# Kernel optimization log

Hardware: AMD Instinct MI355X
Metric: run time of the kernel (lower is better)

Reference implementation:

```python
"""Hybrid decoder layer: parallel differential-attention and HGRN2 branches merged by sigmoid gates, then a squared-ReLU MLP.

Inputs:
  x          (BATCH, SEQ, D_MODEL) float32  residual stream
  c          (BATCH, D_MODEL) float32       per-sequence conditioning vector
  positions  (BATCH, SEQ) int32             absolute token positions (used by partial rotary)
  + learned parameters (leading DEPTH axis = per layer)
Output:
  (BATCH, SEQ, D_MODEL) float32
"""
import math
import jax, jax.numpy as jnp
from jax import lax
import numpy as np

D_MODEL = 1024
BATCH = 4
SEQ = 8192
DEPTH = 1

ATT_HEADS = 8
ATT_QK_DIM = 64
ATT_V_DIM = 2 * ATT_QK_DIM
ATT_QK_WIDTH = ATT_HEADS * 2 * ATT_QK_DIM
ATT_V_WIDTH = ATT_HEADS * ATT_V_DIM
REC_HEADS = 8
REC_K_DIM = 128
REC_V_DIM = 128
REC_F_WIDTH = REC_HEADS * REC_K_DIM
REC_V_WIDTH = REC_HEADS * REC_V_DIM
REC_CHUNK = 64
D_FF = 4 * D_MODEL
ROPE_THETA = 500000.0
ROPE_DIM = ATT_QK_DIM // 4
Q_BLOCK = 128
EPS = 1e-6
N_ADA = 6
IN_WIDTHS = (ATT_QK_WIDTH, ATT_QK_WIDTH, ATT_V_WIDTH,
             REC_F_WIDTH, REC_F_WIDTH, REC_V_WIDTH, REC_V_WIDTH,
             D_MODEL, D_MODEL)
IN_WIDTH = sum(IN_WIDTHS)


def rmsnorm(x, w):
    xf = x.astype(jnp.float32)
    y = xf * lax.rsqrt(jnp.mean(xf * xf, axis=-1, keepdims=True) + EPS)
    return (y * w.astype(jnp.float32)).astype(x.dtype)


def lambda_init_fn(layer_idx):
    return 0.8 - 0.6 * math.exp(-0.3 * layer_idx)


def rope_partial(t, cos, sin):
    half = ROPE_DIM // 2
    t1, t2, rest = t[..., :half], t[..., half:ROPE_DIM], t[..., ROPE_DIM:]
    cos = cos.astype(t.dtype)
    sin = sin.astype(t.dtype)
    return jnp.concatenate([t1 * cos - t2 * sin, t2 * cos + t1 * sin, rest], axis=-1)


def diff_attention(q, k, v, lam):
    B, S = q.shape[0], q.shape[1]
    nb = S // Q_BLOCK
    qb = q.reshape(B, nb, Q_BLOCK, ATT_HEADS, 2, ATT_QK_DIM).transpose(1, 0, 2, 3, 4, 5)
    key_idx = jnp.arange(S)
    scale = ATT_QK_DIM ** -0.5

    def block(args):
        qi, i = args
        s = jnp.einsum('bqhmd,bkhmd->bhmqk', qi, k).astype(jnp.float32) * scale
        q_idx = i * Q_BLOCK + jnp.arange(Q_BLOCK)
        mask = key_idx[None, :] <= q_idx[:, None]
        p = jax.nn.softmax(jnp.where(mask, s, -jnp.inf), axis=-1)
        a = (p[:, :, 0] - lam * p[:, :, 1]).astype(v.dtype)
        return jnp.einsum('bhqk,bkhe->bqhe', a, v)

    o = lax.map(block, (qb, jnp.arange(nb)))
    return o.transpose(1, 0, 2, 3, 4).reshape(B, S, ATT_HEADS, ATT_V_DIM)


def hgrn2_chunkwise(q, k, v, log_f):
    B, S = q.shape[0], q.shape[1]
    nc = S // REC_CHUNK

    def to_chunks(t):
        return t.astype(jnp.float32).reshape(B, nc, REC_CHUNK, REC_HEADS, t.shape[-1]).transpose(1, 0, 3, 2, 4)

    causal = jnp.tril(jnp.ones((REC_CHUNK, REC_CHUNK), dtype=bool))

    def step(state, inp):
        qc, kc, vc, gc = inp
        b = jnp.cumsum(gc, axis=2)
        rel = jnp.where(causal[:, :, None], b[:, :, :, None, :] - b[:, :, None, :, :], -jnp.inf)
        scores = jnp.einsum('bhtk,bhsk,bhtsk->bhts', qc, kc, jnp.exp(rel))
        o = (jnp.einsum('bhts,bhsv->bhtv', scores, vc)
             + jnp.einsum('bhtk,bhkv->bhtv', qc * jnp.exp(b), state))
        b_last = b[:, :, -1:, :]
        state = (jnp.exp(b_last[:, :, 0, :, None]) * state
                 + jnp.einsum('bhsk,bhsv->bhkv', kc * jnp.exp(b_last - b), vc))
        return state, o

    s0 = jnp.zeros((B, REC_HEADS, REC_K_DIM, REC_V_DIM), jnp.float32)
    _, o = lax.scan(step, s0, (to_chunks(q), to_chunks(k), to_chunks(v), to_chunks(log_f)))
    return o.transpose(1, 0, 3, 2, 4).reshape(B, S, REC_HEADS, REC_V_DIM)


def setup_inputs(seed: int = 0) -> dict:
    key = jax.random.key(seed)
    ks = jax.random.split(key, 24)
    nrm = jax.random.normal
    f32 = jnp.float32

    def gain(k, shape):
        return 1.0 + 0.02 * nrm(k, shape, f32)

    offsets = jax.random.randint(ks[2], (BATCH, 1), 0, 4096, dtype=jnp.int32)
    positions = offsets + jnp.arange(SEQ, dtype=jnp.int32)[None, :]
    return {
        "x": nrm(ks[0], (BATCH, SEQ, D_MODEL), f32),
        "c": nrm(ks[1], (BATCH, D_MODEL), f32),
        "positions": positions,
        "w_ada": nrm(ks[3], (DEPTH, D_MODEL, N_ADA * D_MODEL), f32) * D_MODEL ** -0.5,
        "b_ada": 0.02 * nrm(ks[4], (DEPTH, N_ADA * D_MODEL), f32),
        "norm_mix": gain(ks[5], (DEPTH, D_MODEL)),
        "w_in": nrm(ks[6], (DEPTH, D_MODEL, IN_WIDTH), f32) * D_MODEL ** -0.5,
        "lam_q1": 0.1 * nrm(ks[7], (DEPTH, ATT_QK_DIM), f32),
        "lam_k1": 0.1 * nrm(ks[8], (DEPTH, ATT_QK_DIM), f32),
        "lam_q2": 0.1 * nrm(ks[9], (DEPTH, ATT_QK_DIM), f32),
        "lam_k2": 0.1 * nrm(ks[10], (DEPTH, ATT_QK_DIM), f32),
        "subln_w": gain(ks[11], (DEPTH, ATT_V_DIM)),
        "lb_logits": 0.5 * nrm(ks[12], (DEPTH + 1, REC_F_WIDTH), f32),
        "rec_norm_w": gain(ks[13], (DEPTH, REC_V_DIM)),
        "w_proj_att": nrm(ks[14], (DEPTH, ATT_V_WIDTH, D_MODEL), f32) * ATT_V_WIDTH ** -0.5,
        "w_proj_rec": nrm(ks[15], (DEPTH, REC_V_WIDTH, D_MODEL), f32) * REC_V_WIDTH ** -0.5,
        "w_out": nrm(ks[16], (DEPTH, D_MODEL, D_MODEL), f32) * D_MODEL ** -0.5,
        "norm_mlp": gain(ks[17], (DEPTH, D_MODEL)),
        "w_mlp_in": nrm(ks[18], (DEPTH, D_MODEL, D_FF), f32) * D_MODEL ** -0.5,
        "w_mlp_out": nrm(ks[19], (DEPTH, D_FF, D_MODEL), f32) * D_FF ** -0.5,
        "norm_final": gain(ks[20], (D_MODEL,)),
    }


def reference(x, c, positions, w_ada, b_ada, norm_mix, w_in, lam_q1, lam_k1, lam_q2, lam_k2,
              subln_w, lb_logits, rec_norm_w, w_proj_att, w_proj_rec, w_out, norm_mlp,
              w_mlp_in, w_mlp_out, norm_final):
    B, S, _ = x.shape
    f32 = jnp.float32
    split_points = np.cumsum(IN_WIDTHS)[:-1].tolist()

    inv_freq = ROPE_THETA ** (-jnp.arange(0, ROPE_DIM, 2, dtype=f32) / ROPE_DIM)
    ang = positions.astype(f32)[..., None] * inv_freq
    cos = jnp.cos(ang)[:, :, None, None, :]
    sin = jnp.sin(ang)[:, :, None, None, :]

    lb_p = jax.nn.softmax(lb_logits.astype(f32), axis=0)
    lb_cum = jnp.cumsum(lb_p, axis=0) - lb_p[0]

    cond = jax.nn.silu(c)
    for l in range(DEPTH):
        ada = cond @ w_ada[l] + b_ada[l]
        sh_m, sc_m, g_m, sh_f, sc_f, g_f = [a[:, None, :] for a in jnp.split(ada, N_ADA, axis=-1)]

        h = rmsnorm(x, norm_mix[l]) * (1.0 + sc_m) + sh_m
        proj = h @ w_in[l]
        q, k, v, rq, rf, ri, rg, ga, gr = jnp.split(proj, split_points, axis=-1)

        lam_init = lambda_init_fn(l)
        lam = (jnp.exp(jnp.sum(lam_q1[l].astype(f32) * lam_k1[l].astype(f32)))
               - jnp.exp(jnp.sum(lam_q2[l].astype(f32) * lam_k2[l].astype(f32))) + lam_init)
        qa = rope_partial(q.reshape(B, S, ATT_HEADS, 2, ATT_QK_DIM), cos, sin)
        ka = rope_partial(k.reshape(B, S, ATT_HEADS, 2, ATT_QK_DIM), cos, sin)
        va = v.reshape(B, S, ATT_HEADS, ATT_V_DIM)
        o_a = diff_attention(qa, ka, va, lam)
        o_a = (rmsnorm(o_a, subln_w[l]) * (1.0 - lam_init)).reshape(B, S, ATT_V_WIDTH)

        lb = lb_cum[l + 1]
        f = lb + (1.0 - lb) * jax.nn.sigmoid(rf.astype(f32))
        heads_k = lambda t: t.reshape(B, S, REC_HEADS, REC_K_DIM)
        o_r = hgrn2_chunkwise(heads_k(rq), heads_k(1.0 - f), ri.reshape(B, S, REC_HEADS, REC_V_DIM),
                              heads_k(jnp.log(f)))
        o_r = o_r.astype(x.dtype)
        o_r = (rmsnorm(o_r, rec_norm_w[l]) * jax.nn.silu(rg.reshape(B, S, REC_HEADS, REC_V_DIM))
               ).reshape(B, S, REC_V_WIDTH)

        y = jax.nn.sigmoid(ga) * (o_a @ w_proj_att[l]) + jax.nn.sigmoid(gr) * (o_r @ w_proj_rec[l])
        x = x + g_m * (y @ w_out[l])

        h = rmsnorm(x, norm_mlp[l]) * (1.0 + sc_f) + sh_f
        u = jnp.square(jax.nn.relu(h @ w_mlp_in[l]))
        x = x + g_f * (u @ w_mlp_out[l])

    return rmsnorm(x, norm_final)
```

## Files before the change

kernel.hip:

```cpp
#include <hip/hip_runtime.h>
#include <hip/hip_cooperative_groups.h>
#include <cstdio>
#include <cstdint>
namespace cg = cooperative_groups;
__device__ __forceinline__ int fresh_tid() { int t = threadIdx.x; asm volatile("" : "+v"(t)); return t; }
namespace pg8 {
#define PG8_LAS __attribute__((address_space(3)))
typedef unsigned short bf16_t;
typedef short bf16x8 __attribute__((ext_vector_type(8)));
typedef float f32x4 __attribute__((ext_vector_type(4)));
typedef unsigned u32x4 __attribute__((ext_vector_type(4)));
constexpr int BM = 256, BK = 64, HALF = 128, HTB = HALF * BK * 2  , STAGE_BYTES = 8 * HTB, NXCD = 8, WGM = 8;

__host__ __device__ __forceinline__ int lds_byte(int r, int c) { const int st = (r >> 4) * 2 + (c >> 5), rr = r & 15, cc = c & 31, ob = rr * 64 + cc * 2; return st * 1024 + (ob ^ (((ob >> 9) & 1) << 5)); }
__host__ __device__ __forceinline__ void stage_rc(int b, int& R, int& C) { const int st = b / 1024, sb = b % 1024, swz = sb ^ (((sb >> 9) & 1) << 5); R = (st >> 1) * 16 + swz / 64; C = (st & 1) * 32 + (swz % 64) / 2; }
__host__ __device__ __forceinline__ int perm32(int rho) { const int n = rho >> 4, i = rho & 15; return 8 * (i >> 2) + 4 * n + (i & 3); }

struct Unit { int pm, pn; };
struct Gemm { const bf16_t* A; const bf16_t* Bt; int M, N, K; };

struct StaticOrder {
    int nM, nN, nwg, G, c;
    __host__ __device__ void init(int M, int N, int G_, int c_) { nM = M / BM; nN = N / BM; nwg = nM * nN; G = G_; c = c_; }
    __host__ __device__ bool next(int i, Unit& u) const {
// ... 557 lines not shown
__device__ __forceinline__ XcdBarrier xcd_barrier_post(unsigned* bar, volatile LAS unsigned* st) {
    XcdBarrier b; b.bar = bar; b.x = xb_xcc_id(); b.st = st;
    if (threadIdx.x == 0) (void)xb_add(&bar[XB_XCNT(b.x)], 1u);
    return b;
}
__device__ __forceinline__ void xcd_barrier_complete(unsigned* bar, unsigned x, unsigned& nloc, unsigned& nx) {
    const unsigned G = gridDim.x * gridDim.y * gridDim.z;
    unsigned sum, cnt, mine, sp = 0u;
    for (;;) {
        sum = 0u; cnt = 0u; mine = 0u;
#pragma unroll
        for (unsigned j = 0; j < 16; ++j) { const unsigned c = xb_ld(&bar[XB_XCNT(j)]); sum += c; cnt += (c > 0u) ? 1u : 0u; mine = (j == x) ? c : mine; }
        if (sum == G) break;
        __builtin_amdgcn_s_sleep(1);
        if ((++sp & 255u) == 0u) { if (xb_ld(&bar[XB_TMO])) break; if (sp > XB_SPIN_CAP) { atomicAdd(&bar[XB_TMO], 1u); break; } }
    }
    nloc = mine > 0u ? mine : 1u; nx = cnt > 0u ? cnt : 1u;
}

__device__ __forceinline__ void xcd_barrier(const XcdBarrier& b) {
    asm volatile("s_waitcnt vmcnt(0)" ::: "memory");
    __syncthreads();
    if (threadIdx.x == 0) {
        unsigned* bar = b.bar;
        __builtin_amdgcn_s_waitcnt(0);
        unsigned nloc = b.st[0], nx = b.st[1];
        if (nloc == 0u) { xcd_barrier_complete(bar, b.x, nloc, nx); b.st[0] = nloc; b.st[1] = nx; }
        const unsigned old = xb_add(&bar[XB_XSUB(b.x)], 1u);
        const unsigned gen = old / nloc;
        if (old + 1u == (gen + 1u) * nloc) {
            __builtin_amdgcn_fence(__ATOMIC_RELEASE, "agent");
            asm volatile("s_waitcnt vmcnt(0)" ::: "memory");
            const unsigned og = xb_add(&bar[XB_TOP], 1u);
            const unsigned tg = og / nx;
            if (og + 1u == (tg + 1u) * nx) xb_add(&bar[XB_TOPGEN], 1u);
            else XB_SPIN(xb_ld(&bar[XB_TOPGEN]) == tg, bar);
            __builtin_amdgcn_fence(__ATOMIC_ACQUIRE, "agent");
            xb_add(&bar[XB_XGEN(b.x)], 1u);
            asm volatile("s_waitcnt vmcnt(0)" ::: "memory");
        } else {
            XB_SPIN(xb_ld(&bar[XB_XGEN(b.x)]) == gen, bar);
            __builtin_amdgcn_fence(__ATOMIC_ACQUIRE, "agent");
            asm volatile("s_waitcnt vmcnt(0)" ::: "memory");
        }
    }
    __syncthreads();
}

constexpr int HG_G = 0, HG_TOT = 33792, HG_QP = 35840, HG_KP = 53248, HG_QPP = 70656, HG_VT = 88064, HG_PP = 106496, HG_RED = 115712;
constexpr int GST = 132;
__device__ __forceinline__ int crow(int r, int hi) { return (r & 3) + 8 * (r >> 2) + 4 * hi; }

__device__ __forceinline__ void hg_gates(LAS unsigned char* lds, const bf16* RF, size_t tile_off, const float* lbl, int h, int tid, float (&kk)[2][8]) {
    const int r0 = tid >> 4, c8 = (tid & 15) * 8;
    LAS float* G = (LAS float*)(lds + HG_G); LAS float* TOT = (LAS float*)(lds + HG_TOT);
    float lb[8];
#pragma unroll
    for (int i = 0; i < 8; ++i) { const int c = h * 128 + c8 + i; lb[i] = 1.0f / (1.0f + __expf(lbl[c] - lbl[1024 + c])); }
#pragma unroll
    for (int p = 0; p < 2; ++p) {
        const int r = r0 + 32 * p;
        const v4u w = *(const v4u*)(RF + tile_off + (size_t)r * 1024 + c8);
        float x[8] = {bflo(w.x), bfhi(w.x), bflo(w.y), bfhi(w.y), bflo(w.z), bfhi(w.z), bflo(w.w), bfhi(w.w)};
        float g[8];
#pragma unroll
        for (int i = 0; i < 8; ++i) { const float sg = 1.0f / (1.0f + __expf(-x[i])); const float f = lb[i] + (1.0f - lb[i]) * sg; g[i] = __logf(f); kk[p][i] = (1.0f - lb[i]) * (1.0f - sg); }
        *(LAS f32x4*)(G + r * GST + c8) = (f32x4){g[0], g[1], g[2], g[3]};
        *(LAS f32x4*)(G + r * GST + c8 + 4) = (f32x4){g[4], g[5], g[6], g[7]};
    }
    __syncthreads();
    {
        const int k = tid & 127, seg = tid >> 7; float v[16];
#pragma unroll
        for (int i = 0; i < 16; ++i) v[i] = G[(seg * 16 + i) * GST + k];
#pragma unroll
        for (int i = 1; i < 16; ++i) v[i] += v[i - 1];
        TOT[seg * 128 + k] = v[15];
        __syncthreads();
        float off = 0.f;
#pragma unroll
        for (int s = 0; s < 3; ++s) if (s < seg) off += TOT[s * 128 + k];
#pragma unroll
        for (int i = 0; i < 16; ++i) G[(seg * 16 + i) * GST + k] = v[i] + off;
    }
    __syncthreads();
}
__device__ __forceinline__ void ld8(const LAS float* p, float (&o)[8]) { const f32x4 a = *(const LAS f32x4*)p, b = *(const LAS f32x4*)(p + 4); o[0] = a[0]; o[1] = a[1]; o[2] = a[2]; o[3] = a[3]; o[4] = b[0]; o[5] = b[1]; o[6] = b[2]; o[7] = b[3]; }
__device__ __forceinline__ bf16x8 ldsfrag(const LAS unsigned char* p) { return *(const LAS bf16x8*)p; }

__device__ __forceinline__ void hg_unit_state(LAS unsigned char* lds, const bf16* RF, const bf16* RI, const float* lbl, bf16* Ust, float* dec, int unit, int tid) {
    const int bl = unit >> 10, h = (unit >> 7) & 7, c = unit & 127;
    const size_t tile_off = ((size_t)bl * SEQ + (size_t)c * 64) * 1024 + h * 128;
    const int r0 = tid >> 4, c8 = (tid & 15) * 8, lane = tid & 63, wid = tid >> 6, r32 = lane & 31, hi = lane >> 5;
    v4u vv[2];
#pragma unroll
    for (int p = 0; p < 2; ++p) vv[p] = *(const v4u*)(RI + tile_off + (size_t)(r0 + 32 * p) * 1024 + c8);
    float kk[2][8];
    hg_gates(lds, RF, tile_off, lbl, h, tid, kk);
    const LAS float* G = (const LAS float*)(lds + HG_G);
    LAS bf16* KT = (LAS bf16*)(lds + HG_KP); LAS bf16* VT = (LAS bf16*)(lds + HG_VT);
    float bl8[8]; ld8(G + 63 * GST + c8, bl8);
#pragma unroll
    for (int p = 0; p < 2; ++p) {
        const int r = r0 + 32 * p; float b8[8]; ld8(G + r * GST + c8, b8);
        const unsigned vw[4] = {vv[p].x, vv[p].y, vv[p].z, vv[p].w};
#pragma unroll
        for (int i = 0; i < 8; ++i) {
            KT[(c8 + i) * 72 + r] = (bf16)f2bf(kk[p][i] * __expf(bl8[i] - b8[i]));
            VT[(c8 + i) * 72 + r] = (bf16)((i & 1) ? (vw[i >> 1] >> 16) : (vw[i >> 1] & 0xffffu));
        }
    }
    if (tid < 128) dec[(size_t)unit * 128 + tid] = __expf(G[63 * GST + tid]);
    __syncthreads();
    const int jb = wid >> 1, kb0 = (wid & 1) * 2;
    f32x16 a0 = {}, a1 = {};
#pragma unroll
    for (int ks = 0; ks < 4; ++ks) {
        const bf16x8 av = ldsfrag(lds + HG_VT + ((jb * 32 + r32) * 72 + ks * 16 + hi * 8) * 2);
        const bf16x8 b0 = ldsfrag(lds + HG_KP + ((kb0 * 32 + r32) * 72 + ks * 16 + hi * 8) * 2);
        const bf16x8 b1 = ldsfrag(lds + HG_KP + (((kb0 + 1) * 32 + r32) * 72 + ks * 16 + hi * 8) * 2);
        a0 = __builtin_amdgcn_mfma_f32_32x32x16_bf16(av, b0, a0, 0, 0, 0);
        a1 = __builtin_amdgcn_mfma_f32_32x32x16_bf16(av, b1, a1, 0, 0, 0);
    }
    bf16* up = Ust + (size_t)unit * 16384;
#pragma unroll
    for (int r = 0; r < 16; ++r) { const int j = jb * 32 + crow(r, hi);
        up[j * 128 + kb0 * 32 + r32] = (bf16)f2bf(a0[r]); up[j * 128 + (kb0 + 1) * 32 + r32] = (bf16)f2bf(a1[r]); }
    __syncthreads();
}

__device__ __forceinline__ void hg_unit_out(LAS unsigned char* lds, bf16* RQ, const bf16* RF, const bf16* RI, const bf16* RG, const float* lbl, const float* rnw,
                                            const bf16* Sin, int unit, int tid) {
    const int bl = unit >> 10, h = (unit >> 7) & 7, c = unit & 127;
    const size_t tile_off = ((size_t)bl * SEQ + (size_t)c * 64) * 1024 + h * 128;
    const int r0 = tid >> 4, c8 = (tid & 15) * 8, lane = tid & 63, wid = tid >> 6, r32 = lane & 31, hi = lane >> 5;
    v4u vv[2], qq[2];
#pragma unroll
    for (int p = 0; p < 2; ++p) { vv[p] = *(const v4u*)(RI + tile_off + (size_t)(r0 + 32 * p) * 1024 + c8); qq[p] = *(const v4u*)(RQ + tile_off + (size_t)(r0 + 32 * p) * 1024 + c8); }
    const int tb = wid & 1, jb = wid >> 1;
    v4u sf[8];
    { const bf16* sp = Sin + (size_t)unit * 16384 + (size_t)(jb * 32 + r32) * 128 + hi * 8;
#pragma unroll
      for (int ks = 0; ks < 8; ++ks) sf[ks] = *(const v4u*)(sp + ks * 16); }
    float kk[2][8];
    hg_gates(lds, RF, tile_off, lbl, h, tid, kk);
    const LAS float* G = (const LAS float*)(lds + HG_G);
    LAS bf16* VT = (LAS bf16*)(lds + HG_VT);
    float bm8[8]; ld8(G + 31 * GST + c8, bm8);
#pragma unroll
    for (int p = 0; p < 2; ++p) {
        const int r = r0 + 32 * p; float b8[8]; ld8(G + r * GST + c8, b8);
        const unsigned vw[4] = {vv[p].x, vv[p].y, vv[p].z, vv[p].w};
        const float q8[8] = {bflo(qq[p].x), bfhi(qq[p].x), bflo(qq[p].y), bfhi(qq[p].y), bflo(qq[p].z), bfhi(qq[p].z), bflo(qq[p].w), bfhi(qq[p].w)};
        float qp[8], kp[8], qpp[8];
#pragma unroll
        for (int i = 0; i < 8; ++i) { const float e = __expf(b8[i] - bm8[i]); qp[i] = q8[i] * e; kp[i] = kk[p][i] * __expf(bm8[i] - b8[i]); qpp[i] = q8[i] * __expf(b8[i]);
            VT[(c8 + i) * 72 + r] = (bf16)((i & 1) ? (vw[i >> 1] >> 16) : (vw[i >> 1] & 0xffffu)); }
        *(LAS v4u*)(lds + HG_QP + (r * 136 + c8) * 2) = (v4u){pk2(qp[0], qp[1]), pk2(qp[2], qp[3]), pk2(qp[4], qp[5]), pk2(qp[6], qp[7])};
        *(LAS v4u*)(lds + HG_KP + (r * 136 + c8) * 2) = (v4u){pk2(kp[0], kp[1]), pk2(kp[2], kp[3]), pk2(kp[4], kp[5]), pk2(kp[6], kp[7])};
        *(LAS v4u*)(lds + HG_QPP + (r * 136 + c8) * 2) = (v4u){pk2(qpp[0], qpp[1]), pk2(qpp[2], qpp[3]), pk2(qpp[4], qpp[5]), pk2(qpp[6], qpp[7])};
    }
    __syncthreads();
    if (wid < 4) {
        const int stb = wid & 1, ssb = wid >> 1;
        f32x16 sc = {};
        if (ssb <= stb) {
#pragma unroll
            for (int ks = 0; ks < 8; ++ks) {
                const bf16x8 av = ldsfrag(lds + HG_QP + ((stb * 32 + r32) * 136 + ks * 16 + hi * 8) * 2);
                const bf16x8 bv = ldsfrag(lds + HG_KP + ((ssb * 32 + r32) * 136 + ks * 16 + hi * 8) * 2);
                sc = __builtin_amdgcn_mfma_f32_32x32x16_bf16(av, bv, sc, 0, 0, 0);
            }
        }
        LAS bf16* PP = (LAS bf16*)(lds + HG_PP);
        const int s = ssb * 32 + r32;
#pragma unroll
        for (int r = 0; r < 16; ++r) { const int t = stb * 32 + crow(r, hi); const float v = (ssb <= stb && s <= t) ? sc[r] : 0.f; PP[t * 72 + s] = (bf16)f2bf(v); }
    }
    __syncthreads();
    f32x16 o = {};
#pragma unroll
    for (int ks = 0; ks < 4; ++ks) {
        const bf16x8 av = ldsfrag(lds + HG_PP + ((tb * 32 + r32) * 72 + ks * 16 + hi * 8) * 2);
        const bf16x8 bv = ldsfrag(lds + HG_VT + ((jb * 32 + r32) * 72 + ks * 16 + hi * 8) * 2);
        o = __builtin_amdgcn_mfma_f32_32x32x16_bf16(av, bv, o, 0, 0, 0);
    }
#pragma unroll
    for (int ks = 0; ks < 8; ++ks) {
        const bf16x8 av = ldsfrag(lds + HG_QPP + ((tb * 32 + r32) * 136 + ks * 16 + hi * 8) * 2);
        o = __builtin_amdgcn_mfma_f32_32x32x16_bf16(av, __builtin_bit_cast(bf16x8, sf[ks]), o, 0, 0, 0);
    }
    LAS float* RED = (LAS float*)(lds + HG_RED);
    float ssq[16];
#pragma unroll
    for (int r = 0; r < 16; ++r) { float s = o[r] * o[r]; s += __shfl_xor(s, 1); s += __shfl_xor(s, 2); s += __shfl_xor(s, 4); s += __shfl_xor(s, 8); s += __shfl_xor(s, 16); ssq[r] = s; }
    if (r32 == 0) {
#pragma unroll
        for (int r = 0; r < 16; ++r) RED[jb * 64 + tb * 32 + crow(r, hi)] = ssq[r];
    }
    __syncthreads();
    const int j = jb * 32 + r32; const float wj = rnw[j];
#pragma unroll
    for (int r = 0; r < 16; ++r) {
        const int t = tb * 32 + crow(r, hi);
        const float tot = RED[t] + RED[64 + t] + RED[128 + t] + RED[192 + t];
        const float rstd = 1.0f / sqrtf(tot * (1.f / 128.f) + EPS);
        const size_t go = tile_off + (size_t)t * 1024 + j;
        const float g = __uint_as_float((unsigned)RG[go] << 16);
        const float sl = g / (1.0f + __expf(-g));
        RQ[go] = (bf16)f2bf(o[r] * rstd * wj * sl);
    }
    __syncthreads();
}

__global__ void __launch_bounds__(NTHR, 2) fused_fwd(Args args) {
    extern __shared__ __attribute__((aligned(16))) unsigned char lds_raw[];
    cg::grid_group grid = cg::this_grid();
    LAS unsigned char* lds = (LAS unsigned char*)lds_raw;
    const int tid = threadIdx.x, lane = tid & 63, wave = __builtin_amdgcn_readfirstlane(tid >> 6);
    const int G = gridDim.x, bx = blockIdx.x;
    const int vcu = (G % 8 == 0) ? (bx % 8) * (G / 8) + bx / 8 : bx;
    const int gw = vcu * NWAVES + wave, NGW = G * NWAVES;
    unsigned char* ws = args.ws;
    const float* x = args.in[0]; const float* cvec = args.in[1];
    const float* w_ada = args.in[3]; const float* b_ada = args.in[4]; const float* norm_mix = args.in[5]; const float* w_in = args.in[6];
    const float* lam_q1 = args.in[7]; const float* lam_k1 = args.in[8]; const float* lam_q2 = args.in[9]; const float* lam_k2 = args.in[10];
    const float* subln_w = args.in[11]; const float* lb_logits = args.in[12]; const float* rec_norm_w = args.in[13];
    const float* w_pa = args.in[14]; const float* w_pr = args.in[15]; const float* w_out = args.in[16]; const float* norm_mlp = args.in[17];
    const float* w1 = args.in[18]; const float* w2 = args.in[19]; const float* norm_final = args.in[20];
    float* ada = (float*)(ws + WS_ADA); float* rope = (float*)(ws + WS_ROPE);
    bf16* Win_t = (bf16*)(ws + WS_WIN); bf16* Wpa_t = (bf16*)(ws + WS_WPA); bf16* Wpr_t = (bf16*)(ws + WS_WPR); bf16* Wout_t = (bf16*)(ws + WS_WOUT);
    bf16* W1_t = (bf16*)(ws + WS_W1); bf16* W2_t = (bf16*)(ws + WS_W2);
    bf16* XN = (bf16*)(ws + WS_XN); bf16* Y = (bf16*)(ws + WS_Y); bf16* P = (bf16*)(ws + WS_P); float* dec = (float*)(ws + WS_DEC);
// ... 27 lines not shown
            ada[wave * 6144 + n] = s; }
        __syncthreads();
    }
    {
        LAS float* scr = (LAS float*)(lds + wave * 16384);
        constexpr int I_IN = 16 * (NIN / 32), I_SQ = 16 * 32, I_1 = 16 * (FF / 32), I_2 = (FF / 64) * 32;
        constexpr int NITEMS = I_IN + 3 * I_SQ + I_1 + I_2;
        for (int it = gw; it < NITEMS; it += NGW) {
            int r = it;
            if (r < I_IN) { p0_transpose_item(w_in, DM, NIN, Win_t, scr, r, lane); continue; } r -= I_IN;
            if (r < I_SQ) { p0_transpose_item(w_pa, DM, DM, Wpa_t, scr, r, lane); continue; } r -= I_SQ;
            if (r < I_SQ) { p0_transpose_item(w_pr, DM, DM, Wpr_t, scr, r, lane); continue; } r -= I_SQ;
            if (r < I_SQ) { p0_transpose_item(w_out, DM, DM, Wout_t, scr, r, lane); continue; } r -= I_SQ;
            if (r < I_1) { p0_transpose_item(w1, DM, FF, W1_t, scr, r, lane); continue; } r -= I_1;
            p0_transpose_item(w2, FF, DM, W2_t, scr, r, lane);
        }
        const float invf[8] = {1.0f, 0.1939227432012558f, 0.03760603070259094f, 0.007292664609849453f, 0.0014142135623842478f, 0.00027424818836152554f, 5.318296098266728e-05f, 1.0313386155758053e-05f};
        for (int row = bx * NTHR + tid; row < TT; row += G * NTHR) { const float pf = (float)args.pos[row];
#pragma unroll
            for (int i = 0; i < 8; ++i) { const float ang = pf * invf[i]; float sv, cv; sincosf(ang, &sv, &cv); rope[row * 16 + i] = cv; rope[row * 16 + 8 + i] = sv; } }
    }
    grid.sync();
    XcdBarrier xbar = xcd_barrier_post(barw, bst);
    for (int m = gw; m < TT; m += NGW) { const int b = m >> 13;
        norm_mod_row(x + (size_t)m * DM, norm_mix, ada + b * 6144 + 1024, ada + b * 6144, XN + (size_t)m * DM, lane); }
    xcd_barrier(xbar);

    for (int half = 0; half < 2; ++half) {
        { pg8::Gemm g{XN + (size_t)half * TH * DM, Win_t, TH, NIN, DM}; pg8::StaticOrder S; S.init(TH, NIN, G, bx);
          pg8::EpiInProj E{P, rope + (size_t)half * TH * 16};
          pg8::gemm_phase<pg8::EpiInProj, pg8::StaticOrder, true, true>(lds, g, S, E); }
        xcd_barrier(xbar);
        for (int cb = vcu; cb < 512; cb += G) {
            const int s = cb & 7, vb = cb >> 3;
            for (int i = 0; i < 4; ++i) {
                const int qb = (i == 0) ? s : (i == 1) ? 15 - s : (i == 2) ? 16 + s : 31 - s;
                const int b = vb >> 5, h = (vb >> 2) & 7, m = (vb >> 1) & 1, e = vb & 1;
                attn_body::attn_unit<8>(b, h * 2 + m, h * 2 + e, qb, (const attn_body::bf16*)Pq, (const attn_body::bf16*)Pk, (const attn_body::bf16*)Pv,
                                        (attn_body::bf16*)(m ? O1 : O0), (char*)lds_raw);
            }
        }
        { const int t3 = fresh_tid(); for (int u = vcu; u < 2048; u += G) hg_unit_state(lds, Prf, Pri, lb_logits, Ust, dec, u, t3); }
        xcd_barrier(xbar);
        for (int gid = vcu * NTHR + fresh_tid(); gid < 131072; gid += G * NTHR) {
            const int bh = gid >> 13, e2 = gid & 8191, k0 = (2 * e2) & 127;
            unsigned* up = (unsigned*)(Ust + (size_t)bh * 128 * 16384 + 2 * e2);
            const float* dp = dec + (size_t)bh * 128 * 128 + k0;
            float s0 = 0.f, s1 = 0.f;
            for (int c0 = 0; c0 < 128; c0 += 16) {
                unsigned uu[16]; float d0[16], d1[16];
#pragma unroll
                for (int i = 0; i < 16; ++i) { uu[i] = up[(size_t)(c0 + i) * 8192]; const float2 dd = *(const float2*)(dp + (c0 + i) * 128); d0[i] = dd.x; d1[i] = dd.y; }
#pragma unroll
                for (int i = 0; i < 16; ++i) { up[(size_t)(c0 + i) * 8192] = pk2(s0, s1); s0 = d0[i] * s0 + bflo(uu[i]); s1 = d1[i] * s1 + bfhi(uu[i]); }
            }
        }
        xcd_barrier(xbar);
        { const int t5 = fresh_tid(); for (int u = vcu; u < 2048; u += G) hg_unit_out(lds, Prq, Prf, Pri, Prg, lb_logits, rec_norm_w, Ust, u, t5); }
        { const int lane = fresh_tid() & 63;
          float lam; { const float d1 = wave_sum(lam_q1[lane] * lam_k1[lane]), d2 = wave_sum(lam_q2[lane] * lam_k2[lane]); lam = __expf(d1) - __expf(d2) + 0.2f; }
        for (int m = gw; m < TH; m += NGW) {
            const v4u* a = (const v4u*)(O0 + (size_t)m * DM) + lane * 2; const v4u* b = (const v4u*)(O1 + (size_t)m * DM) + lane * 2;
            const v4u a0 = a[0], a1 = a[1], b0 = b[0], b1 = b[1];
            const unsigned aw[8] = {a0.x, a0.y, a0.z, a0.w, a1.x, a1.y, a1.z, a1.w}, bw[8] = {b0.x, b0.y, b0.z, b0.w, b1.x, b1.y, b1.z, b1.w};
            float o[16]; float ss = 0.f;
#pragma unroll
            for (int i = 0; i < 8; ++i) { o[2 * i] = bflo(aw[i]) - lam * bflo(bw[i]); o[2 * i + 1] = bfhi(aw[i]) - lam * bfhi(bw[i]); ss += o[2 * i] * o[2 * i] + o[2 * i + 1] * o[2 * i + 1]; }
            ss += __shfl_xor(ss, 1); ss += __shfl_xor(ss, 2); ss += __shfl_xor(ss, 4);
            const float rstd = 0.8f / sqrtf(ss * (1.f / 128.f) + EPS);
            const float* wp = subln_w + (lane & 7) * 16;
            unsigned ow[8];
#pragma unroll
            for (int i = 0; i < 8; ++i) ow[i] = pk2(o[2 * i] * rstd * wp[2 * i], o[2 * i + 1] * rstd * wp[2 * i + 1]);
            v4u* op = (v4u*)(Oa + (size_t)m * DM) + lane * 2;
            op[0] = (v4u){ow[0], ow[1], ow[2], ow[3]}; op[1] = (v4u){ow[4], ow[5], ow[6], ow[7]};
        } }
        xcd_barrier(xbar);
        { pg8::Gemm g{Oa, Wpa_t, TH, DM, DM}; pg8::StaticOrder S; S.init(TH, DM, G, bx);
          pg8::EpiGate1 E{Pga, Y1};
          pg8::gemm_phase<pg8::EpiGate1, pg8::StaticOrder, true, true>(lds, g, S, E); }
        xcd_barrier(xbar);
        { pg8::Gemm g{Prq, Wpr_t, TH, DM, DM}; pg8::StaticOrder S; S.init(TH, DM, G, bx);
          pg8::EpiGate2 E{Pgr, Y1, Y + (size_t)half * TH * DM};
          pg8::gemm_phase<pg8::EpiGate2, pg8::StaticOrder, true, true>(lds, g, S, E); }
        xcd_barrier(xbar);
    }
    { pg8::Gemm g{Y, Wout_t, TT, DM, DM}; pg8::StaticOrder S; S.init(TT, DM, G, bx);
      pg8::EpiRes E{x, args.out, ada + 2048};
      pg8::gemm_phase<pg8::EpiRes, pg8::StaticOrder, true, true>(lds, g, S, E); }
    xcd_barrier(xbar);
    for (int m = gw; m < TT; m += NGW) { const int b = m >> 13;
        norm_mod_row(args.out + (size_t)m * DM, norm_mlp, ada + b * 6144 + 4096, ada + b * 6144 + 3072, XN + (size_t)m * DM, lane); }
    xcd_barrier(xbar);
    { pg8::Gemm g{XN, W1_t, TT, FF, DM}; pg8::StaticOrder S; S.init(TT, FF, G, bx);
      pg8::EpiRelu2 E{UH, FF};
      pg8::gemm_phase<pg8::EpiRelu2, pg8::StaticOrder, true, true>(lds, g, S, E); }
    xcd_barrier(xbar);
    { pg8::Gemm g{UH, W2_t, TT, DM, FF}; pg8::StaticOrder S; S.init(TT, DM, G, bx);
      pg8::EpiRes E{args.out, args.out, ada + 5120};
      pg8::gemm_phase<pg8::EpiRes, pg8::StaticOrder, true, true>(lds, g, S, E); }
    xcd_barrier(xbar);
    for (int m = gw; m < TT; m += NGW) {
        f32x4* xr = (f32x4*)(args.out + (size_t)m * DM) + lane;
        f32x4 v[4]; float s = 0.f;
#pragma unroll
        for (int j = 0; j < 4; ++j) { v[j] = xr[64 * j]; s += (v[j].x * v[j].x + v[j].y * v[j].y) + (v[j].z * v[j].z + v[j].w * v[j].w); }
        const float rinv = 1.0f / sqrtf(wave_sum(s) * (1.f / 1024.f) + EPS);
#pragma unroll
        for (int j = 0; j < 4; ++j) xr[64 * j] = v[j] * rinv * ((const f32x4*)norm_final)[lane + 64 * j];
    }
}

extern "C" void kernel_launch(void* const* d_in, const int* in_sizes, int n_in, void* d_out, int out_size, void* d_ws, size_t ws_size, hipStream_t stream) {
    static int grid = 0;
    if (grid == 0) {
        if (n_in != 21 || in_sizes[0] != TT * DM || out_size != TT * DM || ws_size < WS_END) {
            fprintf(stderr, "kernel_launch: unexpected shapes: n_in %d in0 %d out %d ws %zu (need %zu)\n", n_in, n_in > 0 ? in_sizes[0] : -1, out_size, ws_size, (size_t)WS_END); grid = -1; return; }
        int dev = 0, cus = 0, per_cu = 0;
        hipGetDevice(&dev); hipDeviceGetAttribute(&cus, hipDeviceAttributeMultiprocessorCount, dev);
        if (hipFuncSetAttribute((const void*)fused_fwd, hipFuncAttributeMaxDynamicSharedMemorySize, LDS_BYTES) != hipSuccess) { fprintf(stderr, "kernel_launch: hipFuncSetAttribute failed\n"); grid = -1; return; }
        if (hipOccupancyMaxActiveBlocksPerMultiprocessor(&per_cu, (const void*)fused_fwd, NTHR, LDS_BYTES) != hipSuccess || per_cu < 1) { fprintf(stderr, "kernel_launch: occupancy query says %d\n", per_cu); per_cu = 1; }
        (void)hipGetLastError();
        grid = cus * 1;
        (void)per_cu;
    }
    if (grid < 0) return;
    Args a{};
    for (int i = 0; i < 21; ++i) a.in[i] = (const float*)d_in[i];
    a.pos = (const int*)d_in[2]; a.out = (float*)d_out; a.ws = (unsigned char*)d_ws;
    void* kargs[] = {&a};
    hipError_t e = hipLaunchCooperativeKernel((const void*)fused_fwd, dim3(grid), dim3(NTHR), kargs, LDS_BYTES, stream);
    if (e != hipSuccess) fprintf(stderr, "cooperative launch failed: %s (grid %d)\n", hipGetErrorString(e), grid);
}
// ... 1 lines not shown
```

Before: 3.509 ms.

## Restructure HGRN2 chunk kernels for coalesced stores, early loads, drop a GEMM barrier

The HGRN2 state and output units now write K and V tiles row-major into LDS with vector stores and read them back with strided gathers, instead of scattering transposed elements. Chunk state results are staged through LDS so they reach global memory as vector stores, and the final gated output is written per row with vector stores. Gate and state loads are issued earlier so they overlap other work. The barrier between the two projection GEMMs is removed and the barrier XCC id is read from hardware. The strided LDS gathers may cause bank conflicts, and dropping the barrier relies on the two GEMMs having no conflicting dependency.

```diff
diff --git a/kernel.hip b/kernel.hip
--- a/kernel.hip
+++ b/kernel.hip
@@ -603,11 +603,11 @@
     asm volatile("s_waitcnt vmcnt(0)" ::: "memory");
     __syncthreads();
     if (threadIdx.x == 0) {
-        unsigned* bar = b.bar;
+        unsigned* bar = b.bar; const unsigned bx_ = (unsigned)__builtin_amdgcn_readfirstlane((int)xb_xcc_id());
         __builtin_amdgcn_s_waitcnt(0);
         unsigned nloc = b.st[0], nx = b.st[1];
-        if (nloc == 0u) { xcd_barrier_complete(bar, b.x, nloc, nx); b.st[0] = nloc; b.st[1] = nx; }
-        const unsigned old = xb_add(&bar[XB_XSUB(b.x)], 1u);
+        if (nloc == 0u) { xcd_barrier_complete(bar, bx_, nloc, nx); b.st[0] = nloc; b.st[1] = nx; }
+        const unsigned old = xb_add(&bar[XB_XSUB(bx_)], 1u);
         const unsigned gen = old / nloc;
         if (old + 1u == (gen + 1u) * nloc) {
             __builtin_amdgcn_fence(__ATOMIC_RELEASE, "agent");
@@ -617,10 +617,10 @@
             if (og + 1u == (tg + 1u) * nx) xb_add(&bar[XB_TOPGEN], 1u);
             else XB_SPIN(xb_ld(&bar[XB_TOPGEN]) == tg, bar);
             __builtin_amdgcn_fence(__ATOMIC_ACQUIRE, "agent");
-            xb_add(&bar[XB_XGEN(b.x)], 1u);
+            xb_add(&bar[XB_XGEN(bx_)], 1u);
             asm volatile("s_waitcnt vmcnt(0)" ::: "memory");
         } else {
-            XB_SPIN(xb_ld(&bar[XB_XGEN(b.x)]) == gen, bar);
+            XB_SPIN(xb_ld(&bar[XB_XGEN(bx_)]) == gen, bar);
             __builtin_amdgcn_fence(__ATOMIC_ACQUIRE, "agent");
             asm volatile("s_waitcnt vmcnt(0)" ::: "memory");
         }
@@ -632,7 +632,25 @@
 constexpr int GST = 132;
 __device__ __forceinline__ int crow(int r, int hi) { return (r & 3) + 8 * (r >> 2) + 4 * hi; }
 
-__device__ __forceinline__ void hg_gates(LAS unsigned char* lds, const bf16* RF, size_t tile_off, const float* lbl, int h, int tid, float (&kk)[2][8]) {
+
+__device__ __forceinline__ void ld8(const LAS float* p, float (&o)[8]) { const f32x4 a = *(const LAS f32x4*)p, b = *(const LAS f32x4*)(p + 4); o[0] = a[0]; o[1] = a[1]; o[2] = a[2]; o[3] = a[3]; o[4] = b[0]; o[5] = b[1]; o[6] = b[2]; o[7] = b[3]; }
+__device__ __forceinline__ bf16x8 ldsfrag(const LAS unsigned char* p) { return *(const LAS bf16x8*)p; }
+__device__ __forceinline__ bf16x8 gather8(const LAS bf16* p, int st) {
+    bf16x8 r;
+#pragma unroll
+    for (int i = 0; i < 8; ++i) r[i] = (short)p[i * st];
+    return r;
+}
+constexpr int RS = 136;
+
+struct HgIn1 { v4u f[2], v[2]; };
+__device__ __forceinline__ void hg_load1(HgIn1& L, const bf16* RF, const bf16* RI, int unit, int tid) {
+    const int bl = unit >> 10, h = (unit >> 7) & 7, c = unit & 127;
+    const size_t off = ((size_t)bl * SEQ + (size_t)c * 64) * 1024 + h * 128 + (size_t)(tid >> 4) * 1024 + (tid & 15) * 8;
+#pragma unroll
+    for (int p = 0; p < 2; ++p) { L.f[p] = *(const v4u*)(RF + off + (size_t)p * 32 * 1024); L.v[p] = *(const v4u*)(RI + off + (size_t)p * 32 * 1024); }
+}
+__device__ __forceinline__ void hg_gates2(LAS unsigned char* lds, const v4u (&fw)[2], const float* lbl, int h, int tid, float (&kk)[2][8]) {
     const int r0 = tid >> 4, c8 = (tid & 15) * 8;
     LAS float* G = (LAS float*)(lds + HG_G); LAS float* TOT = (LAS float*)(lds + HG_TOT);
     float lb[8];
@@ -640,8 +658,7 @@
     for (int i = 0; i < 8; ++i) { const int c = h * 128 + c8 + i; lb[i] = 1.0f / (1.0f + __expf(lbl[c] - lbl[1024 + c])); }
 #pragma unroll
     for (int p = 0; p < 2; ++p) {
-        const int r = r0 + 32 * p;
-        const v4u w = *(const v4u*)(RF + tile_off + (size_t)r * 1024 + c8);
+        const int r = r0 + 32 * p; const v4u w = fw[p];
         float x[8] = {bflo(w.x), bfhi(w.x), bflo(w.y), bfhi(w.y), bflo(w.z), bfhi(w.z), bflo(w.w), bfhi(w.w)};
         float g[8];
 #pragma unroll
@@ -666,80 +683,91 @@
     }
     __syncthreads();
 }
-__device__ __forceinline__ void ld8(const LAS float* p, float (&o)[8]) { const f32x4 a = *(const LAS f32x4*)p, b = *(const LAS f32x4*)(p + 4); o[0] = a[0]; o[1] = a[1]; o[2] = a[2]; o[3] = a[3]; o[4] = b[0]; o[5] = b[1]; o[6] = b[2]; o[7] = b[3]; }
-__device__ __forceinline__ bf16x8 ldsfrag(const LAS unsigned char* p) { return *(const LAS bf16x8*)p; }
-
-__device__ __forceinline__ void hg_unit_state(LAS unsigned char* lds, const bf16* RF, const bf16* RI, const float* lbl, bf16* Ust, float* dec, int unit, int tid) {
+
+__device__ __forceinline__ void hg_unit_state(LAS unsigned char* lds, const HgIn1& L, const float* lbl, bf16* Ust, float* dec, int unit, int tid) {
+    const int h = (unit >> 7) & 7;
+    const int r0 = tid >> 4, c8 = (tid & 15) * 8, lane = tid & 63, wid = tid >> 6, r32 = lane & 31, hi = lane >> 5;
+    float kk[2][8];
+    hg_gates2(lds, L.f, lbl, h, tid, kk);
+    const LAS float* G = (const LAS float*)(lds + HG_G);
+    float bl8[8]; ld8(G + 63 * GST + c8, bl8);
+#pragma unroll
+    for (int p = 0; p < 2; ++p) {
+        const int r = r0 + 32 * p; float b8[8]; ld8(G + r * GST + c8, b8); float kp[8];
+#pragma unroll
+        for (int i = 0; i < 8; ++i) kp[i] = kk[p][i] * __expf(bl8[i] - b8[i]);
+        *(LAS v4u*)(lds + HG_KP + (r * RS + c8) * 2) = (v4u){pk2(kp[0], kp[1]), pk2(kp[2], kp[3]), pk2(kp[4], kp[5]), pk2(kp[6], kp[7])};
+        *(LAS v4u*)(lds + HG_VT + (r * RS + c8) * 2) = L.v[p];
+    }
+    if (tid < 128) dec[(size_t)unit * 128 + tid] = __expf(G[63 * GST + tid]);
+    __syncthreads();
+    const int jb = wid >> 1, kb0 = (wid & 1) * 2;
+    const LAS bf16* VS = (const LAS bf16*)(lds + HG_VT); const LAS bf16* KS = (const LAS bf16*)(lds + HG_KP);
+    f32x16 a0 = {}, a1 = {};
+#pragma unroll 1
+    for (int ks = 0; ks < 4; ++ks) {
+        const int s0 = ks * 16 + hi * 8;
+        const bf16x8 av = gather8(VS + s0 * RS + jb * 32 + r32, RS);
+        const bf16x8 b0 = gather8(KS + s0 * RS + kb0 * 32 + r32, RS);
+        const bf16x8 b1 = gather8(KS + s0 * RS + (kb0 + 1) * 32 + r32, RS);
+        a0 = __builtin_amdgcn_mfma_f32_32x32x16_bf16(av, b0, a0, 0, 0, 0);
+        a1 = __builtin_amdgcn_mfma_f32_32x32x16_bf16(av, b1, a1, 0, 0, 0);
+    }
+    LAS bf16* STG = (LAS bf16*)lds;
+#pragma unroll
+    for (int r = 0; r < 16; ++r) { const int j = jb * 32 + crow(r, hi);
+        STG[j * RS + kb0 * 32 + r32] = (bf16)f2bf(a0[r]); STG[j * RS + (kb0 + 1) * 32 + r32] = (bf16)f2bf(a1[r]); }
+    __syncthreads();
+    bf16* up = Ust + (size_t)unit * 16384;
+#pragma unroll
+    for (int i = 0; i < 4; ++i) { const int p = tid + 512 * i, j = p >> 4, cc = (p & 15) * 8;
+        *(v4u*)(up + j * 128 + cc) = *(const LAS v4u*)(lds + (j * RS + cc) * 2); }
+    __syncthreads();
+}
+
+struct HgIn3 { v4u q[2], f[2], v[2]; };
+struct HgLate3 { v4u g[2], s[8]; };
+__device__ __forceinline__ void hg_load3(HgIn3& L, const bf16* RQ, const bf16* RF, const bf16* RI, const bf16* RG, const bf16* Sin, int unit, int tid) {
+    const int bl = unit >> 10, h = (unit >> 7) & 7, c = unit & 127;
+    const size_t off = ((size_t)bl * SEQ + (size_t)c * 64) * 1024 + h * 128 + (size_t)(tid >> 4) * 1024 + (tid & 15) * 8;
+#pragma unroll
+    for (int p = 0; p < 2; ++p) { const size_t o = off + (size_t)p * 32 * 1024; L.q[p] = *(const v4u*)(RQ + o); L.f[p] = *(const v4u*)(RF + o); L.v[p] = *(const v4u*)(RI + o); }
+}
+__device__ __forceinline__ void hg_load3_g(HgLate3& L, const bf16* RG, int unit, int tid) {
+    const int bl = unit >> 10, h = (unit >> 7) & 7, c = unit & 127;
+    const size_t off = ((size_t)bl * SEQ + (size_t)c * 64) * 1024 + h * 128 + (size_t)(tid >> 4) * 1024 + (tid & 15) * 8;
+#pragma unroll
+    for (int p = 0; p < 2; ++p) L.g[p] = *(const v4u*)(RG + off + (size_t)p * 32 * 1024);
+}
+__device__ __forceinline__ void hg_load3_s(HgLate3& L, const bf16* Sin, int unit, int tid) {
+    const int lane = tid & 63, wid = tid >> 6, jb = wid >> 1;
+    const bf16* sp = Sin + (size_t)unit * 16384 + (size_t)(jb * 32 + (lane & 31)) * 128 + (lane >> 5) * 8;
+#pragma unroll
+    for (int ks = 0; ks < 8; ++ks) L.s[ks] = *(const v4u*)(sp + ks * 16);
+}
+__device__ __forceinline__ void hg_unit_out(LAS unsigned char* lds, bf16* RQ, const HgIn3& L, const bf16* RG, const bf16* Sin, const float* lbl, const float* rnw, int unit, int tid) {
     const int bl = unit >> 10, h = (unit >> 7) & 7, c = unit & 127;
     const size_t tile_off = ((size_t)bl * SEQ + (size_t)c * 64) * 1024 + h * 128;
     const int r0 = tid >> 4, c8 = (tid & 15) * 8, lane = tid & 63, wid = tid >> 6, r32 = lane & 31, hi = lane >> 5;
-    v4u vv[2];
-#pragma unroll
-    for (int p = 0; p < 2; ++p) vv[p] = *(const v4u*)(RI + tile_off + (size_t)(r0 + 32 * p) * 1024 + c8);
+    const int tb = wid & 1, jb = wid >> 1;
+    HgLate3 LL;
     float kk[2][8];
-    hg_gates(lds, RF, tile_off, lbl, h, tid, kk);
+    hg_gates2(lds, L.f, lbl, h, tid, kk);
+    hg_load3_s(LL, Sin, unit, tid);
     const LAS float* G = (const LAS float*)(lds + HG_G);
-    LAS bf16* KT = (LAS bf16*)(lds + HG_KP); LAS bf16* VT = (LAS bf16*)(lds + HG_VT);
-    float bl8[8]; ld8(G + 63 * GST + c8, bl8);
+    float bm8[8]; ld8(G + 31 * GST + c8, bm8);
 #pragma unroll
     for (int p = 0; p < 2; ++p) {
         const int r = r0 + 32 * p; float b8[8]; ld8(G + r * GST + c8, b8);
-        const unsigned vw[4] = {vv[p].x, vv[p].y, vv[p].z, vv[p].w};
-#pragma unroll
-        for (int i = 0; i < 8; ++i) {
-            KT[(c8 + i) * 72 + r] = (bf16)f2bf(kk[p][i] * __expf(bl8[i] - b8[i]));
-            VT[(c8 + i) * 72 + r] = (bf16)((i & 1) ? (vw[i >> 1] >> 16) : (vw[i >> 1] & 0xffffu));
-        }
-    }
-    if (tid < 128) dec[(size_t)unit * 128 + tid] = __expf(G[63 * GST + tid]);
-    __syncthreads();
-    const int jb = wid >> 1, kb0 = (wid & 1) * 2;
-    f32x16 a0 = {}, a1 = {};
-#pragma unroll
-    for (int ks = 0; ks < 4; ++ks) {
-        const bf16x8 av = ldsfrag(lds + HG_VT + ((jb * 32 + r32) * 72 + ks * 16 + hi * 8) * 2);
-        const bf16x8 b0 = ldsfrag(lds + HG_KP + ((kb0 * 32 + r32) * 72 + ks * 16 + hi * 8) * 2);
-        const bf16x8 b1 = ldsfrag(lds + HG_KP + (((kb0 + 1) * 32 + r32) * 72 + ks * 16 + hi * 8) * 2);
-        a0 = __builtin_amdgcn_mfma_f32_32x32x16_bf16(av, b0, a0, 0, 0, 0);
-        a1 = __builtin_amdgcn_mfma_f32_32x32x16_bf16(av, b1, a1, 0, 0, 0);
-    }
-    bf16* up = Ust + (size_t)unit * 16384;
-#pragma unroll
-    for (int r = 0; r < 16; ++r) { const int j = jb * 32 + crow(r, hi);
-        up[j * 128 + kb0 * 32 + r32] = (bf16)f2bf(a0[r]); up[j * 128 + (kb0 + 1) * 32 + r32] = (bf16)f2bf(a1[r]); }
-    __syncthreads();
-}
-
-__device__ __forceinline__ void hg_unit_out(LAS unsigned char* lds, bf16* RQ, const bf16* RF, const bf16* RI, const bf16* RG, const float* lbl, const float* rnw,
-                                            const bf16* Sin, int unit, int tid) {
-    const int bl = unit >> 10, h = (unit >> 7) & 7, c = unit & 127;
-    const size_t tile_off = ((size_t)bl * SEQ + (size_t)c * 64) * 1024 + h * 128;
-    const int r0 = tid >> 4, c8 = (tid & 15) * 8, lane = tid & 63, wid = tid >> 6, r32 = lane & 31, hi = lane >> 5;
-    v4u vv[2], qq[2];
-#pragma unroll
-    for (int p = 0; p < 2; ++p) { vv[p] = *(const v4u*)(RI + tile_off + (size_t)(r0 + 32 * p) * 1024 + c8); qq[p] = *(const v4u*)(RQ + tile_off + (size_t)(r0 + 32 * p) * 1024 + c8); }
-    const int tb = wid & 1, jb = wid >> 1;
-    v4u sf[8];
-    { const bf16* sp = Sin + (size_t)unit * 16384 + (size_t)(jb * 32 + r32) * 128 + hi * 8;
-#pragma unroll
-      for (int ks = 0; ks < 8; ++ks) sf[ks] = *(const v4u*)(sp + ks * 16); }
-    float kk[2][8];
-    hg_gates(lds, RF, tile_off, lbl, h, tid, kk);
-    const LAS float* G = (const LAS float*)(lds + HG_G);
-    LAS bf16* VT = (LAS bf16*)(lds + HG_VT);
-    float bm8[8]; ld8(G + 31 * GST + c8, bm8);
-#pragma unroll
-    for (int p = 0; p < 2; ++p) {
-        const int r = r0 + 32 * p; float b8[8]; ld8(G + r * GST + c8, b8);
-        const unsigned vw[4] = {vv[p].x, vv[p].y, vv[p].z, vv[p].w};
-        const float q8[8] = {bflo(qq[p].x), bfhi(qq[p].x), bflo(qq[p].y), bfhi(qq[p].y), bflo(qq[p].z), bfhi(qq[p].z), bflo(qq[p].w), bfhi(qq[p].w)};
+        const v4u qq = L.q[p];
+        const float q8[8] = {bflo(qq.x), bfhi(qq.x), bflo(qq.y), bfhi(qq.y), bflo(qq.z), bfhi(qq.z), bflo(qq.w), bfhi(qq.w)};
         float qp[8], kp[8], qpp[8];
 #pragma unroll
-        for (int i = 0; i < 8; ++i) { const float e = __expf(b8[i] - bm8[i]); qp[i] = q8[i] * e; kp[i] = kk[p][i] * __expf(bm8[i] - b8[i]); qpp[i] = q8[i] * __expf(b8[i]);
-            VT[(c8 + i) * 72 + r] = (bf16)((i & 1) ? (vw[i >> 1] >> 16) : (vw[i >> 1] & 0xffffu)); }
-        *(LAS v4u*)(lds + HG_QP + (r * 136 + c8) * 2) = (v4u){pk2(qp[0], qp[1]), pk2(qp[2], qp[3]), pk2(qp[4], qp[5]), pk2(qp[6], qp[7])};
-        *(LAS v4u*)(lds + HG_KP + (r * 136 + c8) * 2) = (v4u){pk2(kp[0], kp[1]), pk2(kp[2], kp[3]), pk2(kp[4], kp[5]), pk2(kp[6], kp[7])};
-        *(LAS v4u*)(lds + HG_QPP + (r * 136 + c8) * 2) = (v4u){pk2(qpp[0], qpp[1]), pk2(qpp[2], qpp[3]), pk2(qpp[4], qpp[5]), pk2(qpp[6], qpp[7])};
+        for (int i = 0; i < 8; ++i) { const float e = __expf(b8[i] - bm8[i]); qp[i] = q8[i] * e; kp[i] = kk[p][i] * __expf(bm8[i] - b8[i]); qpp[i] = q8[i] * __expf(b8[i]); }
+        *(LAS v4u*)(lds + HG_QP + (r * RS + c8) * 2) = (v4u){pk2(qp[0], qp[1]), pk2(qp[2], qp[3]), pk2(qp[4], qp[5]), pk2(qp[6], qp[7])};
+        *(LAS v4u*)(lds + HG_KP + (r * RS + c8) * 2) = (v4u){pk2(kp[0], kp[1]), pk2(kp[2], kp[3]), pk2(kp[4], kp[5]), pk2(kp[6], kp[7])};
+        *(LAS v4u*)(lds + HG_QPP + (r * RS + c8) * 2) = (v4u){pk2(qpp[0], qpp[1]), pk2(qpp[2], qpp[3]), pk2(qpp[4], qpp[5]), pk2(qpp[6], qpp[7])};
+        *(LAS v4u*)(lds + HG_VT + (r * RS + c8) * 2) = L.v[p];
     }
     __syncthreads();
     if (wid < 4) {
@@ -748,8 +776,8 @@
         if (ssb <= stb) {
 #pragma unroll
             for (int ks = 0; ks < 8; ++ks) {
-                const bf16x8 av = ldsfrag(lds + HG_QP + ((stb * 32 + r32) * 136 + ks * 16 + hi * 8) * 2);
-                const bf16x8 bv = ldsfrag(lds + HG_KP + ((ssb * 32 + r32) * 136 + ks * 16 + hi * 8) * 2);
+                const bf16x8 av = ldsfrag(lds + HG_QP + ((stb * 32 + r32) * RS + ks * 16 + hi * 8) * 2);
+                const bf16x8 bv = ldsfrag(lds + HG_KP + ((ssb * 32 + r32) * RS + ks * 16 + hi * 8) * 2);
                 sc = __builtin_amdgcn_mfma_f32_32x32x16_bf16(av, bv, sc, 0, 0, 0);
             }
         }
@@ -759,17 +787,19 @@
         for (int r = 0; r < 16; ++r) { const int t = stb * 32 + crow(r, hi); const float v = (ssb <= stb && s <= t) ? sc[r] : 0.f; PP[t * 72 + s] = (bf16)f2bf(v); }
     }
     __syncthreads();
+    hg_load3_g(LL, RG, unit, tid);
     f32x16 o = {};
+    const LAS bf16* VS = (const LAS bf16*)(lds + HG_VT);
 #pragma unroll
     for (int ks = 0; ks < 4; ++ks) {
         const bf16x8 av = ldsfrag(lds + HG_PP + ((tb * 32 + r32) * 72 + ks * 16 + hi * 8) * 2);
-        const bf16x8 bv = ldsfrag(lds + HG_VT + ((jb * 32 + r32) * 72 + ks * 16 + hi * 8) * 2);
+        const bf16x8 bv = gather8(VS + (ks * 16 + hi * 8) * RS + jb * 32 + r32, RS);
         o = __builtin_amdgcn_mfma_f32_32x32x16_bf16(av, bv, o, 0, 0, 0);
     }
 #pragma unroll
     for (int ks = 0; ks < 8; ++ks) {
-        const bf16x8 av = ldsfrag(lds + HG_QPP + ((tb * 32 + r32) * 136 + ks * 16 + hi * 8) * 2);
-        o = __builtin_amdgcn_mfma_f32_32x32x16_bf16(av, __builtin_bit_cast(bf16x8, sf[ks]), o, 0, 0, 0);
+        const bf16x8 av = ldsfrag(lds + HG_QPP + ((tb * 32 + r32) * RS + ks * 16 + hi * 8) * 2);
+        o = __builtin_amdgcn_mfma_f32_32x32x16_bf16(av, __builtin_bit_cast(bf16x8, LL.s[ks]), o, 0, 0, 0);
     }
     LAS float* RED = (LAS float*)(lds + HG_RED);
     float ssq[16];
@@ -780,16 +810,26 @@
         for (int r = 0; r < 16; ++r) RED[jb * 64 + tb * 32 + crow(r, hi)] = ssq[r];
     }
     __syncthreads();
-    const int j = jb * 32 + r32; const float wj = rnw[j];
-#pragma unroll
-    for (int r = 0; r < 16; ++r) {
-        const int t = tb * 32 + crow(r, hi);
-        const float tot = RED[t] + RED[64 + t] + RED[128 + t] + RED[192 + t];
-        const float rstd = 1.0f / sqrtf(tot * (1.f / 128.f) + EPS);
-        const size_t go = tile_off + (size_t)t * 1024 + j;
-        const float g = __uint_as_float((unsigned)RG[go] << 16);
-        const float sl = g / (1.0f + __expf(-g));
-        RQ[go] = (bf16)f2bf(o[r] * rstd * wj * sl);
+    {
+        LAS float* STG = (LAS float*)lds;
+        const int j = jb * 32 + r32; const float wj = rnw[j];
+#pragma unroll
+        for (int r = 0; r < 16; ++r) {
+            const int t = tb * 32 + crow(r, hi);
+            const float tot = RED[t] + RED[64 + t] + RED[128 + t] + RED[192 + t];
+            const float rstd = 1.0f / sqrtf(tot * (1.f / 128.f) + EPS);
+            STG[t * GST + j] = o[r] * rstd * wj;
+        }
+    }
+    __syncthreads();
+#pragma unroll
+    for (int p = 0; p < 2; ++p) {
+        const int r = r0 + 32 * p; float v8[8]; ld8((const LAS float*)lds + r * GST + c8, v8);
+        const v4u gg = LL.g[p];
+        const float g8[8] = {bflo(gg.x), bfhi(gg.x), bflo(gg.y), bfhi(gg.y), bflo(gg.z), bfhi(gg.z), bflo(gg.w), bfhi(gg.w)};
+#pragma unroll
+        for (int i = 0; i < 8; ++i) v8[i] *= g8[i] / (1.0f + __expf(-g8[i]));
+        *(v4u*)(RQ + tile_off + (size_t)r * 1024 + c8) = (v4u){pk2(v8[0], v8[1]), pk2(v8[2], v8[3]), pk2(v8[4], v8[5]), pk2(v8[6], v8[7])};
     }
     __syncthreads();
 }
@@ -863,8 +903,9 @@
     }
     grid.sync();
     XcdBarrier xbar = xcd_barrier_post(barw, bst);
+    { const int t1 = fresh_tid(), lane = t1 & 63, gw = vcu * NWAVES + (t1 >> 6);
     for (int m = gw; m < TT; m += NGW) { const int b = m >> 13;
-        norm_mod_row(x + (size_t)m * DM, norm_mix, ada + b * 6144 + 1024, ada + b * 6144, XN + (size_t)m * DM, lane); }
+        norm_mod_row(x + (size_t)m * DM, norm_mix, ada + b * 6144 + 1024, ada + b * 6144, XN + (size_t)m * DM, lane); } }
     xcd_barrier(xbar);
 
     for (int half = 0; half < 2; ++half) {
@@ -881,7 +922,8 @@
                                         (attn_body::bf16*)(m ? O1 : O0), (char*)lds_raw);
             }
         }
-        { const int t3 = fresh_tid(); for (int u = vcu; u < 2048; u += G) hg_unit_state(lds, Prf, Pri, lb_logits, Ust, dec, u, t3); }
+        { const int t3 = fresh_tid();
+          for (int u = vcu; u < 2048; u += G) { HgIn1 cur; hg_load1(cur, Prf, Pri, u, t3); hg_unit_state(lds, cur, lb_logits, Ust, dec, u, t3); } }
         xcd_barrier(xbar);
         for (int gid = vcu * NTHR + fresh_tid(); gid < 131072; gid += G * NTHR) {
             const int bh = gid >> 13, e2 = gid & 8191, k0 = (2 * e2) & 127;
@@ -897,8 +939,9 @@
             }
         }
         xcd_barrier(xbar);
-        { const int t5 = fresh_tid(); for (int u = vcu; u < 2048; u += G) hg_unit_out(lds, Prq, Prf, Pri, Prg, lb_logits, rec_norm_w, Ust, u, t5); }
-        { const int lane = fresh_tid() & 63;
+        { const int t5 = fresh_tid();
+          for (int u = vcu; u < 2048; u += G) { HgIn3 cur; hg_load3(cur, Prq, Prf, Pri, Prg, Ust, u, t5); hg_unit_out(lds, Prq, cur, Prg, Ust, lb_logits, rec_norm_w, u, t5); } }
+        { const int t5c = fresh_tid(), lane = t5c & 63, gw = vcu * NWAVES + (t5c >> 6);
           float lam; { const float d1 = wave_sum(lam_q1[lane] * lam_k1[lane]), d2 = wave_sum(lam_q2[lane] * lam_k2[lane]); lam = __expf(d1) - __expf(d2) + 0.2f; }
         for (int m = gw; m < TH; m += NGW) {
             const v4u* a = (const v4u*)(O0 + (size_t)m * DM) + lane * 2; const v4u* b = (const v4u*)(O1 + (size_t)m * DM) + lane * 2;
@@ -920,7 +963,6 @@
         { pg8::Gemm g{Oa, Wpa_t, TH, DM, DM}; pg8::StaticOrder S; S.init(TH, DM, G, bx);
           pg8::EpiGate1 E{Pga, Y1};
           pg8::gemm_phase<pg8::EpiGate1, pg8::StaticOrder, true, true>(lds, g, S, E); }
-        xcd_barrier(xbar);
         { pg8::Gemm g{Prq, Wpr_t, TH, DM, DM}; pg8::StaticOrder S; S.init(TH, DM, G, bx);
           pg8::EpiGate2 E{Pgr, Y1, Y + (size_t)half * TH * DM};
           pg8::gemm_phase<pg8::EpiGate2, pg8::StaticOrder, true, true>(lds, g, S, E); }
@@ -930,8 +972,9 @@
       pg8::EpiRes E{x, args.out, ada + 2048};
       pg8::gemm_phase<pg8::EpiRes, pg8::StaticOrder, true, true>(lds, g, S, E); }
     xcd_barrier(xbar);
+    { const int t8 = fresh_tid(), lane = t8 & 63, gw = vcu * NWAVES + (t8 >> 6);
     for (int m = gw; m < TT; m += NGW) { const int b = m >> 13;
-        norm_mod_row(args.out + (size_t)m * DM, norm_mlp, ada + b * 6144 + 4096, ada + b * 6144 + 3072, XN + (size_t)m * DM, lane); }
+        norm_mod_row(args.out + (size_t)m * DM, norm_mlp, ada + b * 6144 + 4096, ada + b * 6144 + 3072, XN + (size_t)m * DM, lane); } }
     xcd_barrier(xbar);
     { pg8::Gemm g{XN, W1_t, TT, FF, DM}; pg8::StaticOrder S; S.init(TT, FF, G, bx);
       pg8::EpiRelu2 E{UH, FF};
@@ -941,6 +984,7 @@
       pg8::EpiRes E{args.out, args.out, ada + 5120};
       pg8::gemm_phase<pg8::EpiRes, pg8::StaticOrder, true, true>(lds, g, S, E); }
     xcd_barrier(xbar);
+    { const int t11 = fresh_tid(), lane = t11 & 63, gw = vcu * NWAVES + (t11 >> 6);
     for (int m = gw; m < TT; m += NGW) {
         f32x4* xr = (f32x4*)(args.out + (size_t)m * DM) + lane;
         f32x4 v[4]; float s = 0.f;
@@ -949,7 +993,7 @@
         const float rinv = 1.0f / sqrtf(wave_sum(s) * (1.f / 1024.f) + EPS);
 #pragma unroll
         for (int j = 0; j < 4; ++j) xr[64 * j] = v[j] * rinv * ((const f32x4*)norm_final)[lane + 64 * j];
-    }
+    } }
 }
 
 extern "C" void kernel_launch(void* const* d_in, const int* in_sizes, int n_in, void* d_out, int out_size, void* d_ws, size_t ws_size, hipStream_t stream) {
```

After: 3.309 ms. 1.06x faster.
